# Kernel tuning notes

Measured on AMD Instinct MI355X. Metric: run time of the kernel, lower is better.

The kernel has to match this reference:

```python
"""One inference step (DEPTH=2 layers) of a YOCO-style hybrid streaming encoder.

Layer pattern: the first DEPTH//2 layers use a multi-scale causal pooling mixer (PoolFormer style),
the remaining layers use forgetting attention (FoX style) that reads ONE shared K/V / log-forget set
produced from the residual stream after the last pooling layer (including its SwiGLU FFN).
Every sub-layer is pre-RMSNorm + residual; attention uses per-head RMS QK-norm.

Inputs:
  x_prompt   (BATCH, SEQ, D_MODEL)              first SEQ frames of BATCH new streams (positions 0..SEQ-1)
  x_sample   (DEC_BATCH, DEC_SEQ, D_MODEL)      next frames of running streams (positions PAST_LEN..)
  state_pool (N_A_LAYERS, DEC_BATCH, POOL_HIST, D_MODEL)  last 15 normed pooling-input rows per pooling layer
  cache_k    (DEC_BATCH, PAST_LEN, N_HEADS, HEAD_DIM)     shared (QK-normed) keys of cached frames
  cache_v    (DEC_BATCH, PAST_LEN, N_HEADS, HEAD_DIM)     shared values of cached frames
  cache_logf (DEC_BATCH, PAST_LEN, N_HEADS)               per-row, per-head log forget values
  weights (see setup_inputs)

Returns the tuple
  (y_prompt        (BATCH, SEQ, D_MODEL),
   y_sample        (DEC_BATCH, DEC_SEQ, D_MODEL),
   pool_state_p    (N_A_LAYERS, BATCH, POOL_HIST, D_MODEL),
   pool_state_s    (N_A_LAYERS, DEC_BATCH, POOL_HIST, D_MODEL),
   k_prompt        (BATCH, SEQ, N_HEADS, HEAD_DIM),
   v_prompt        (BATCH, SEQ, N_HEADS, HEAD_DIM),
   logf_prompt     (BATCH, SEQ, N_HEADS),
   k_sample        (DEC_BATCH, DEC_SEQ, N_HEADS, HEAD_DIM),
   v_sample        (DEC_BATCH, DEC_SEQ, N_HEADS, HEAD_DIM),
   logf_sample     (DEC_BATCH, DEC_SEQ, N_HEADS))
"""
import jax, jax.numpy as jnp
from jax import lax

D_MODEL = 1024
BATCH = 16
SEQ = 4096
DEPTH = 2
DEC_BATCH = 16
DEC_SEQ = 64
PAST_LEN = 1024

N_A_LAYERS = DEPTH // 2
N_B_LAYERS = DEPTH - N_A_LAYERS
POOL_WINDOWS = (2, 4, 8, 16)
N_POOL_GROUPS = len(POOL_WINDOWS)
POOL_GROUP_WIDTH = D_MODEL // N_POOL_GROUPS
POOL_HIST = max(POOL_WINDOWS) - 1
HEAD_DIM = 64
N_HEADS = D_MODEL // HEAD_DIM
ATTN_WIDTH = N_HEADS * HEAD_DIM
D_FF = -(-8 * D_MODEL // (3 * 256)) * 256
Q_BLOCK = 128
RMS_EPS = 1e-6
NEG_INF = -1e30
FORGET_BIAS_INIT = 2.0


def rms_norm(x, g):
    xf = x.astype(jnp.float32)
    y = xf * lax.rsqrt(jnp.mean(xf * xf, axis=-1, keepdims=True) + RMS_EPS)
    return (y * g.astype(jnp.float32)).astype(x.dtype)


def swiglu_ffn(h, w_gate, w_up, w_down):
    return (jax.nn.silu(h @ w_gate) * (h @ w_up)) @ w_down


def pool_mixer(h, prev, pos0, w_groups, scale):
    '''h: (B,S,D) normed input; prev: (B,POOL_HIST,D) preceding normed rows (zeros if none).
    Group g: trailing mean over POOL_WINDOWS[g] frames (count of available frames) minus the frame,
    then per-group linear map; finally per-channel scale. Returns (out, new_state).'''
    S = h.shape[1]
    ext = jnp.concatenate([prev.astype(h.dtype), h], axis=1)
    cs = jnp.cumsum(ext.astype(jnp.float32), axis=1)
    cs = jnp.pad(cs, ((0, 0), (1, 0), (0, 0)))
    end = cs[:, POOL_HIST + 1:POOL_HIST + 1 + S]
    pos = pos0 + jnp.arange(S, dtype=jnp.int32)
    hf = h.astype(jnp.float32)
    outs = []
    for g, w in enumerate(POOL_WINDOWS):
        sl = slice(g * POOL_GROUP_WIDTH, (g + 1) * POOL_GROUP_WIDTH)
        start = cs[:, POOL_HIST + 1 - w:POOL_HIST + 1 - w + S, sl]
        cnt = jnp.minimum(pos + 1, w).astype(jnp.float32)[None, :, None]
        pooled = (end[..., sl] - start) / cnt - hf[..., sl]
        outs.append(jnp.einsum('bsc,cd->bsd', pooled, w_groups[g].astype(jnp.float32)))
    out = jnp.concatenate(outs, axis=-1) * scale.astype(jnp.float32)
    return out.astype(h.dtype), ext[:, -POOL_HIST:]


def shared_kv(x, g_kv, w_k, w_v, w_f, b_f, g_knorm):
    '''Shared key/value side of every forgetting-attention layer.'''
    B, S, _ = x.shape
    h = rms_norm(x, g_kv)
    k = rms_norm((h @ w_k).reshape(B, S, N_HEADS, HEAD_DIM), g_knorm)
    v = (h @ w_v).reshape(B, S, N_HEADS, HEAD_DIM)
    logf = jax.nn.log_sigmoid((h @ w_f + b_f).astype(jnp.float32))
    return k, v, logf


def fox_attend(q, dq, k, dk, v, q_pos, k_pos):
    '''q (B,Tq,H,Dh), dq (B,Tq,H) cumulative log-forget at queries; k,v (B,Tk,H,Dh), dk (B,Tk,H).
    logit[t,s] = q.k/sqrt(Dh) + (D[t] - D[s]) for s <= t.'''
    s = jnp.einsum('bqhd,bkhd->bhqk', q.astype(jnp.float32), k.astype(jnp.float32)) * (HEAD_DIM ** -0.5)
    s = s + (jnp.transpose(dq, (0, 2, 1))[..., :, None] - jnp.transpose(dk, (0, 2, 1))[..., None, :])
    mask = k_pos[None, :] <= q_pos[:, None]
    p = jax.nn.softmax(jnp.where(mask, s, NEG_INF), axis=-1)
    return jnp.einsum('bhqk,bkhd->bqhd', p, v.astype(jnp.float32))


def fox_prompt(q, k, v, logf):
    '''Full-sequence forgetting attention swept in Q_BLOCK-query blocks.'''
    B, S, H, Dh = q.shape
    d = jnp.cumsum(logf.astype(jnp.float32), axis=1)
    nblk = S // Q_BLOCK
    qb = q.reshape(B, nblk, Q_BLOCK, H, Dh).transpose(1, 0, 2, 3, 4)
    dqb = d.reshape(B, nblk, Q_BLOCK, H).transpose(1, 0, 2, 3)
    starts = jnp.arange(nblk, dtype=jnp.int32) * Q_BLOCK
    k_pos = jnp.arange(S, dtype=jnp.int32)

    def one_block(args):
        qi, dqi, st = args
        return fox_attend(qi, dqi, k, d, v, st + jnp.arange(Q_BLOCK, dtype=jnp.int32), k_pos)

    o = lax.map(one_block, (qb, dqb, starts))
    return o.transpose(1, 0, 2, 3, 4).reshape(B, S, H * Dh)


def fox_sample(q, k_all, v_all, logf_all, past):
    B, T, H, Dh = q.shape
    d = jnp.cumsum(logf_all.astype(jnp.float32), axis=1)
    k_pos = jnp.arange(past + T, dtype=jnp.int32)
    q_pos = past + jnp.arange(T, dtype=jnp.int32)
    o = fox_attend(q, d[:, past:], k_all, d, v_all, q_pos, k_pos)
    return o.reshape(B, T, H * Dh)


def setup_inputs(seed: int = 0) -> dict:
    key = jax.random.key(seed)
    ks = jax.random.split(key, 24)

    def nrm(k, shape, s):
        return jax.random.normal(k, shape, jnp.float32) * s

    return {
        'x_prompt': nrm(ks[0], (BATCH, SEQ, D_MODEL), 1.0),
        'x_sample': nrm(ks[1], (DEC_BATCH, DEC_SEQ, D_MODEL), 1.0),
        'state_pool': nrm(ks[2], (N_A_LAYERS, DEC_BATCH, POOL_HIST, D_MODEL), 1.0),
        'cache_k': nrm(ks[3], (DEC_BATCH, PAST_LEN, N_HEADS, HEAD_DIM), 1.0),
        'cache_v': nrm(ks[4], (DEC_BATCH, PAST_LEN, N_HEADS, HEAD_DIM), 1.0),
        'cache_logf': jax.nn.log_sigmoid(FORGET_BIAS_INIT + nrm(ks[5], (DEC_BATCH, PAST_LEN, N_HEADS), 1.0)),
        'g_mix': 1.0 + nrm(ks[6], (DEPTH, D_MODEL), 0.02),
        'g_ffn': 1.0 + nrm(ks[7], (DEPTH, D_MODEL), 0.02),
        'pool_w': nrm(ks[8], (N_A_LAYERS, N_POOL_GROUPS, POOL_GROUP_WIDTH, POOL_GROUP_WIDTH), POOL_GROUP_WIDTH ** -0.5),
        'pool_scale': 1.0 + nrm(ks[9], (N_A_LAYERS, D_MODEL), 0.02),
        'g_kv': 1.0 + nrm(ks[10], (D_MODEL,), 0.02),
        'w_k': nrm(ks[11], (D_MODEL, ATTN_WIDTH), D_MODEL ** -0.5),
        'w_v': nrm(ks[12], (D_MODEL, ATTN_WIDTH), D_MODEL ** -0.5),
        'w_f': nrm(ks[13], (D_MODEL, N_HEADS), D_MODEL ** -0.5),
        'b_f': FORGET_BIAS_INIT + nrm(ks[14], (N_HEADS,), 0.1),
        'g_knorm': 1.0 + nrm(ks[15], (HEAD_DIM,), 0.02),
        'w_q': nrm(ks[16], (N_B_LAYERS, D_MODEL, ATTN_WIDTH), D_MODEL ** -0.5),
        'g_qnorm': 1.0 + nrm(ks[17], (N_B_LAYERS, HEAD_DIM), 0.02),
        'w_o': nrm(ks[18], (N_B_LAYERS, ATTN_WIDTH, D_MODEL), ATTN_WIDTH ** -0.5),
        'w_gate': nrm(ks[19], (DEPTH, D_MODEL, D_FF), D_MODEL ** -0.5),
        'w_up': nrm(ks[20], (DEPTH, D_MODEL, D_FF), D_MODEL ** -0.5),
        'w_down': nrm(ks[21], (DEPTH, D_FF, D_MODEL), D_FF ** -0.5),
    }


def reference(x_prompt, x_sample, state_pool, cache_k, cache_v, cache_logf,
              g_mix, g_ffn, pool_w, pool_scale,
              g_kv, w_k, w_v, w_f, b_f, g_knorm,
              w_q, g_qnorm, w_o,
              w_gate, w_up, w_down):
    past = cache_k.shape[1]
    B, S, _ = x_prompt.shape
    Bs, Ss, _ = x_sample.shape
    xp, xs = x_prompt, x_sample
    pool_new_p, pool_new_s = [], []
    for l in range(DEPTH):
        if l < N_A_LAYERS:
            hp = rms_norm(xp, g_mix[l])
            hs = rms_norm(xs, g_mix[l])
            yp, stp = pool_mixer(hp, jnp.zeros((B, POOL_HIST, D_MODEL), hp.dtype), 0, pool_w[l], pool_scale[l])
            ys, sts = pool_mixer(hs, state_pool[l], past, pool_w[l], pool_scale[l])
            pool_new_p.append(stp)
            pool_new_s.append(sts)
            xp = xp + yp
            xs = xs + ys
        else:
            j = l - N_A_LAYERS
            if j == 0:
                k_p, v_p, logf_p = shared_kv(xp, g_kv, w_k, w_v, w_f, b_f, g_knorm)
                k_s, v_s, logf_s = shared_kv(xs, g_kv, w_k, w_v, w_f, b_f, g_knorm)
                k_all = jnp.concatenate([cache_k.astype(k_s.dtype), k_s], axis=1)
                v_all = jnp.concatenate([cache_v.astype(v_s.dtype), v_s], axis=1)
                logf_all = jnp.concatenate([cache_logf.astype(jnp.float32), logf_s], axis=1)
            hp = rms_norm(xp, g_mix[l])
            hs = rms_norm(xs, g_mix[l])
            qp = rms_norm((hp @ w_q[j]).reshape(B, S, N_HEADS, HEAD_DIM), g_qnorm[j])
            qs = rms_norm((hs @ w_q[j]).reshape(Bs, Ss, N_HEADS, HEAD_DIM), g_qnorm[j])
            op = fox_prompt(qp, k_p, v_p, logf_p).astype(xp.dtype)
            os_ = fox_sample(qs, k_all, v_all, logf_all, past).astype(xs.dtype)
            xp = xp + op @ w_o[j]
            xs = xs + os_ @ w_o[j]
        xp = xp + swiglu_ffn(rms_norm(xp, g_ffn[l]), w_gate[l], w_up[l], w_down[l])
        xs = xs + swiglu_ffn(rms_norm(xs, g_ffn[l]), w_gate[l], w_up[l], w_down[l])
    pool_state_p = jnp.stack(pool_new_p, axis=0)
    pool_state_s = jnp.stack(pool_new_s, axis=0)
    return (xp, xs, pool_state_p, pool_state_s, k_p, v_p, logf_p, k_s, v_s, logf_s)
```

## Files before the change

### kernel.hip

```cpp
#include <hip/hip_runtime.h>
#include <hip/hip_cooperative_groups.h>
#include <cstdio>
#include <cstdint>
namespace cg = cooperative_groups;
namespace pg8 {
#define PG8_LAS __attribute__((address_space(3)))
typedef unsigned short bf16_t;
typedef short bf16x8 __attribute__((ext_vector_type(8)));
typedef float f32x4 __attribute__((ext_vector_type(4)));
typedef unsigned u32x4 __attribute__((ext_vector_type(4)));
constexpr int BM = 256, BK = 64, HALF = 128, HTB = HALF * BK * 2  , STAGE_BYTES = 8 * HTB, NXCD = 8, WGM = 8;

__host__ __device__ __forceinline__ int lds_byte(int r, int c) { const int st = (r >> 4) * 2 + (c >> 5), rr = r & 15, cc = c & 31, ob = rr * 64 + cc * 2; return st * 1024 + (ob ^ (((ob >> 9) & 1) << 5)); }
__host__ __device__ __forceinline__ void stage_rc(int b, int& R, int& C) { const int st = b / 1024, sb = b % 1024, swz = sb ^ (((sb >> 9) & 1) << 5); R = (st >> 1) * 16 + swz / 64; C = (st & 1) * 32 + (swz % 64) / 2; }
__host__ __device__ __forceinline__ int perm32(int rho) { const int n = rho >> 4, i = rho & 15; return 8 * (i >> 2) + 4 * n + (i & 3); }

struct Unit { int pm, pn; };
struct Gemm { const bf16_t* A; const bf16_t* Bt; int M, N, K; int lda; int acol_pn; };

struct StaticOrder {
    int nM, nN, nwg, G, c;
    __host__ __device__ void init(int M, int N, int G_, int c_) { nM = M / BM; nN = N / BM; nwg = nM * nN; G = G_; c = c_; }
    __host__ __device__ bool next(int i, Unit& u) const {
        const long L = (long)i * G + c; if (L >= nwg) return false;
// ... 504 lines not shown
#undef WAIT_BAR
}

#define LAS __attribute__((address_space(3)))
typedef unsigned short bf16;
typedef unsigned v4u __attribute__((ext_vector_type(4)));
typedef unsigned v2u __attribute__((ext_vector_type(2)));
typedef float f32x4 __attribute__((ext_vector_type(4)));
typedef float f32x16 __attribute__((ext_vector_type(16)));
typedef short bf16x8 __attribute__((ext_vector_type(8)));

constexpr int MP = 65536, MS = 1024, MT = MP + MS, DMODEL = 1024, FF = 2816, SEQL = 4096, PAST = 1024, SSQ_ = 64, KVS = PAST + SSQ_;
constexpr float LOG2E = 1.4426950408889634f;
constexpr size_t MiB = 1u << 20;
constexpr size_t WS_WPOOL = 0, WS_WGU0 = 1 * MiB, WS_WGU1 = 12 * MiB, WS_WDN0 = 23 * MiB, WS_WDN1 = 29 * MiB, WS_WKVQ = 35 * MiB, WS_WO = 42 * MiB,
                 WS_RSTD = 44 * MiB, WS_SSQ = 45 * MiB, WS_DK2 = 50 * MiB, WS_DKS = 54 * MiB, WS_XB = 64 * MiB, WS_PB = 194 * MiB, WS_R1 = 324 * MiB,
                 WS_KB = WS_R1, WS_VB = WS_R1 + 130 * MiB, WS_QB = WS_R1 + 260 * MiB, WS_GN = 56 * MiB, WS_CTL = 57 * MiB, WS_KVQS = 58 * MiB, WS_END = WS_R1 + 390 * MiB;
constexpr int LDS_BYTES = 147456;
constexpr int DK_OFF = 86016;
static_assert(attn_body::ATTN_LDS_BYTES <= DK_OFF && DK_OFF + 16384 <= LDS_BYTES && pg8::STAGE_BYTES <= LDS_BYTES, "LDS map");

__device__ __forceinline__ float wave_sum(float v) {
#pragma unroll
    for (int o = 1; o < 64; o <<= 1) v += __shfl_xor(v, o);
    return v;
}
__device__ __forceinline__ float wave_max(float v) {
#pragma unroll
    for (int o = 1; o < 64; o <<= 1) v = fmaxf(v, __shfl_xor(v, o));
    return v;
}
__device__ __forceinline__ unsigned pk2(float lo, float hi) { return pg8::cvt_pk_bf16(lo, hi); }
__device__ __forceinline__ float bf2f(unsigned short b) { return __uint_as_float((unsigned)b << 16); }
__device__ __forceinline__ int crow(int r, int hi) { return (r & 3) + 8 * (r >> 2) + 4 * hi; }

struct RmOff { int off; __device__ __forceinline__ int operator()(int n) const { return off + n; } };
struct RmGU  { int up;  __device__ __forceinline__ int operator()(int n) const { return 256 * (n >> 7) + (n & 127) + up * 128; } };
struct RmKVQ { int base; __device__ __forceinline__ int operator()(int n) const { const int l = n & 255; return base + (n & ~255) + 128 * ((l >> 5) & 1) + 32 * (l >> 6) + (l & 31); } };

template <class RowMap> __device__ __forceinline__ void transpose_item(const float* W, int K, int N, bf16* WT, const RowMap rm, const float* kgain, const float* nscale, LAS float* scr, int item, int lane) {
    const int nblk = N / 32, kb = item / nblk, nb = item % nblk, k0 = 64 * kb, n0 = 32 * nb;
    const float ns = nscale ? nscale[n0 + (lane & 31)] : 1.f;
#pragma unroll 8
    for (int i = 0; i < 32; ++i) { const int kk = 2 * i + (lane >> 5); float v = W[(size_t)(k0 + kk) * N + n0 + (lane & 31)] * ns; if (kgain) v *= kgain[k0 + kk]; scr[kk * 33 + (lane & 31)] = v; }
    asm volatile("s_waitcnt lgkmcnt(0)" ::: "memory");
    const int c = lane & 7;
#pragma unroll
    for (int j = 0; j < 4; ++j) { const int n = (lane >> 3) + 8 * j; const LAS float* s = scr + (8 * c) * 33 + n;
        v4u o; o.x = pk2(s[0 * 33], s[1 * 33]); o.y = pk2(s[2 * 33], s[3 * 33]); o.z = pk2(s[4 * 33], s[5 * 33]); o.w = pk2(s[6 * 33], s[7 * 33]);
        *(v4u*)(WT + (size_t)rm(n0 + n) * K + k0 + 8 * c) = o; }
    asm volatile("s_waitcnt lgkmcnt(0)" ::: "memory");
}

#define XB_TMO      128
#define XB_XCNT(j)  (256  + 64 * (j))
#define XB_XSUB(j)  (1280 + 64 * (j))
#define XB_XGEN(j)  (2304 + 64 * (j))
#define XB_TOP      3328
#define XB_TOPGEN   3392
#define XCD_BAR_WORDS 3456
#define XB_SPIN_CAP (1u << 18)

__device__ __forceinline__ unsigned xb_ld(unsigned* p)              { return __hip_atomic_load(p, __ATOMIC_RELAXED, __HIP_MEMORY_SCOPE_AGENT); }
__device__ __forceinline__ unsigned xb_add(unsigned* p, unsigned v) { return __hip_atomic_fetch_add(p, v, __ATOMIC_RELAXED, __HIP_MEMORY_SCOPE_AGENT); }
__device__ __forceinline__ unsigned xb_xcc_id() { return (unsigned)__builtin_amdgcn_s_getreg((3 << 11) | 20) & 0xFu; }
#define XB_SPIN(cond, bar) do { unsigned _sp = 0; while (cond) { __builtin_amdgcn_s_sleep(1); \
    if ((++_sp & 255u) == 0u) { if (xb_ld(&(bar)[XB_TMO])) break; if (_sp > XB_SPIN_CAP) { atomicAdd(&(bar)[XB_TMO], 1u); break; } } } } while (0)

struct XcdBarrier {
    unsigned* bar; unsigned x;
    volatile LAS unsigned* st;
};

__device__ __forceinline__ XcdBarrier xcd_barrier_post(unsigned* bar, volatile LAS unsigned* st) {
    XcdBarrier b; b.bar = bar; b.x = xb_xcc_id(); b.st = st;
    if (threadIdx.x == 0) (void)xb_add(&bar[XB_XCNT(b.x)], 1u);
    return b;
}
__device__ __forceinline__ void xcd_barrier_complete(unsigned* bar, unsigned x, unsigned& nloc, unsigned& nx) {
    const unsigned G = gridDim.x * gridDim.y * gridDim.z;
    unsigned sum, cnt, mine, sp = 0u;
    for (;;) {
        sum = 0u; cnt = 0u; mine = 0u;
#pragma unroll
        for (unsigned j = 0; j < 16; ++j) { const unsigned c = xb_ld(&bar[XB_XCNT(j)]); sum += c; cnt += (c > 0u) ? 1u : 0u; mine = (j == x) ? c : mine; }
        if (sum == G) break;
        __builtin_amdgcn_s_sleep(1);
        if ((++sp & 255u) == 0u) { if (xb_ld(&bar[XB_TMO])) break; if (sp > XB_SPIN_CAP) { atomicAdd(&bar[XB_TMO], 1u); break; } }
    }
    nloc = mine > 0u ? mine : 1u; nx = cnt > 0u ? cnt : 1u;
}

__device__ __forceinline__ void xcd_barrier(const XcdBarrier& b) {
    asm volatile("s_waitcnt vmcnt(0)" ::: "memory");
    __syncthreads();
    if (threadIdx.x == 0) {
        unsigned* bar = b.bar;
        __builtin_amdgcn_s_waitcnt(0);
        unsigned nloc = b.st[0], nx = b.st[1];
        if (nloc == 0u) { xcd_barrier_complete(bar, b.x, nloc, nx); b.st[0] = nloc; b.st[1] = nx; }
        const unsigned old = xb_add(&bar[XB_XSUB(b.x)], 1u);
        const unsigned gen = old / nloc;
        if (old + 1u == (gen + 1u) * nloc) {
            __builtin_amdgcn_fence(__ATOMIC_RELEASE, "agent");
            asm volatile("s_waitcnt vmcnt(0)" ::: "memory");
            const unsigned og = xb_add(&bar[XB_TOP], 1u);
            const unsigned tg = og / nx;
            if (og + 1u == (tg + 1u) * nx) xb_add(&bar[XB_TOPGEN], 1u);
            else XB_SPIN(xb_ld(&bar[XB_TOPGEN]) == tg, bar);
            __builtin_amdgcn_fence(__ATOMIC_ACQUIRE, "agent");
            xb_add(&bar[XB_XGEN(b.x)], 1u);
            asm volatile("s_waitcnt vmcnt(0)" ::: "memory");
        } else {
            XB_SPIN(xb_ld(&bar[XB_XGEN(b.x)]) == gen, bar);
            __builtin_amdgcn_fence(__ATOMIC_ACQUIRE, "agent");
            asm volatile("s_waitcnt vmcnt(0)" ::: "memory");
        }
    }
    __syncthreads();
}

struct Args { const float* in[22]; float* out; unsigned char* ws; };
enum { I_XP = 0, I_XS, I_SP, I_CK, I_CV, I_CL, I_GMIX, I_GFFN, I_PW, I_PS, I_GKV, I_WK, I_WV, I_WF, I_BF, I_GKN, I_WQ, I_GQN, I_WO, I_WG, I_WU, I_WD };

template <int W> __device__ __forceinline__ void pool_item(const float* xb_, const float* rstd, const float* sp_, int t0, bool smp, f32x4 gm, bf16* pb_, float* ps_, int pst) {
    f32x4 halo[W - 1], mn[16];
    if (t0 > 0) {
#pragma unroll
        for (int i = 0; i < W - 1; ++i) { const int t = t0 - (W - 1) + i; halo[i] = (*(const f32x4*)(xb_ + (size_t)t * 1024) * rstd[t]) * gm; }
    } else if (smp) {
#pragma unroll
        for (int i = 0; i < W - 1; ++i) halo[i] = *(const f32x4*)(sp_ + (size_t)(15 - (W - 1) + i) * 1024);
    } else {
#pragma unroll
        for (int i = 0; i < W - 1; ++i) halo[i] = (f32x4){0.f, 0.f, 0.f, 0.f};
    }
#pragma unroll
    for (int r = 0; r < 16; ++r) mn[r] = (*(const f32x4*)(xb_ + (size_t)(t0 + r) * 1024) * rstd[t0 + r]) * gm;
    f32x4 s = {0.f, 0.f, 0.f, 0.f};
#pragma unroll
    for (int i = 0; i < W - 1; ++i) s += halo[i];
#pragma unroll
    for (int r = 0; r < 16; ++r) {
        const int t = t0 + r; s += mn[r];
        const int cnt = (smp || t + 1 >= W) ? W : t + 1;
        const f32x4 p = s * (1.0f / (float)cnt) - mn[r];
        v2u pw; pw.x = pk2(p[0], p[1]); pw.y = pk2(p[2], p[3]);
        *(v2u*)(pb_ + (size_t)r * 1024) = pw;
        if (t >= pst) *(f32x4*)(ps_ + (size_t)(t - pst) * 1024) = mn[r];
        s -= (r - (W - 1) >= 0) ? mn[r - (W - 1) >= 0 ? r - (W - 1) : 0] : halo[r < W - 1 ? r : 0];
    }
}

__device__ __forceinline__ void sample_attn(int b, int h, const float* ck, const float* cv, const bf16* KB, const bf16* VB, const bf16* QB, const float* dks, bf16* OB,
                                            LAS unsigned char* lds, int tid, int lane, int wid) {
    constexpr int RS = 144;
    LAS unsigned char* Ks = lds; LAS unsigned char* Vs = lds + 128 * RS; LAS float* comb = (LAS float*)(lds + 2 * 128 * RS);
    const int r32 = lane & 31, hi = lane >> 5, qh = wid & 1, kg = wid >> 1;
    const int qrow = MP + b * 64 + qh * 32 + r32;
    bf16x8 qf[4];
#pragma unroll
    for (int d0 = 0; d0 < 4; ++d0) qf[d0] = *(const bf16x8*)(QB + (size_t)qrow * 1024 + h * 64 + d0 * 16 + hi * 8);
    const int qpos = PAST + qh * 32 + r32; const float dq2 = dks[qpos];
    float m = -1e30f, l = 0.f; f32x16 o0 = {}, o1 = {};
    const int kk = tid >> 2, dseg = (tid & 3) * 16;
    f32x4 kr[4], vr[4];
#define SA_LOAD(c) do { const int j_ = 128 * (c) + kk; \
        if (j_ < PAST) { const f32x4* pk_ = (const f32x4*)(ck + (((size_t)b * PAST + j_) * 16 + h) * 64 + dseg); const f32x4* pv_ = (const f32x4*)(cv + (((size_t)b * PAST + j_) * 16 + h) * 64 + dseg); \
            _Pragma("unroll") for (int i_ = 0; i_ < 4; ++i_) { kr[i_] = pk_[i_]; vr[i_] = pv_[i_]; } } \
        else if (j_ < KVS) { const v4u* pk_ = (const v4u*)(KB + (size_t)(MP + b * 64 + j_ - PAST) * 1024 + h * 64 + dseg); const v4u* pv_ = (const v4u*)(VB + (size_t)(MP + b * 64 + j_ - PAST) * 1024 + h * 64 + dseg); \
            _Pragma("unroll") for (int i_ = 0; i_ < 2; ++i_) { const v4u a_ = pk_[i_], c_ = pv_[i_]; \
                kr[2 * i_] = (f32x4){__uint_as_float(a_.x << 16), __uint_as_float(a_.x & 0xffff0000u), __uint_as_float(a_.y << 16), __uint_as_float(a_.y & 0xffff0000u)}; \
                kr[2 * i_ + 1] = (f32x4){__uint_as_float(a_.z << 16), __uint_as_float(a_.z & 0xffff0000u), __uint_as_float(a_.w << 16), __uint_as_float(a_.w & 0xffff0000u)}; \
                vr[2 * i_] = (f32x4){__uint_as_float(c_.x << 16), __uint_as_float(c_.x & 0xffff0000u), __uint_as_float(c_.y << 16), __uint_as_float(c_.y & 0xffff0000u)}; \
                vr[2 * i_ + 1] = (f32x4){__uint_as_float(c_.z << 16), __uint_as_float(c_.z & 0xffff0000u), __uint_as_float(c_.w << 16), __uint_as_float(c_.w & 0xffff0000u)}; } } \
        else { _Pragma("unroll") for (int i_ = 0; i_ < 4; ++i_) { kr[i_] = (f32x4){0.f, 0.f, 0.f, 0.f}; vr[i_] = (f32x4){0.f, 0.f, 0.f, 0.f}; } } } while (0)
    SA_LOAD(0);
    for (int c = 0; c < 9; ++c) {
        __syncthreads();
        {
            v4u a, bq;
            a.x = pk2(kr[0][0], kr[0][1]); a.y = pk2(kr[0][2], kr[0][3]); a.z = pk2(kr[1][0], kr[1][1]); a.w = pk2(kr[1][2], kr[1][3]);
            bq.x = pk2(kr[2][0], kr[2][1]); bq.y = pk2(kr[2][2], kr[2][3]); bq.z = pk2(kr[3][0], kr[3][1]); bq.w = pk2(kr[3][2], kr[3][3]);
            *(LAS v4u*)(Ks + kk * RS + dseg * 2) = a; *(LAS v4u*)(Ks + kk * RS + dseg * 2 + 16) = bq;
            a.x = pk2(vr[0][0], vr[0][1]); a.y = pk2(vr[0][2], vr[0][3]); a.z = pk2(vr[1][0], vr[1][1]); a.w = pk2(vr[1][2], vr[1][3]);
            bq.x = pk2(vr[2][0], vr[2][1]); bq.y = pk2(vr[2][2], vr[2][3]); bq.z = pk2(vr[3][0], vr[3][1]); bq.w = pk2(vr[3][2], vr[3][3]);
            *(LAS v4u*)(Vs + kk * RS + dseg * 2) = a; *(LAS v4u*)(Vs + kk * RS + dseg * 2 + 16) = bq;
        }
        __syncthreads();
        if (c + 1 < 9) SA_LOAD(c + 1);
        const int kvb = 128 * c + 32 * kg;
        if (kvb < KVS) {
            f32x16 s = {};
#pragma unroll
            for (int d0 = 0; d0 < 4; ++d0) { const bf16x8 kf = *(const LAS bf16x8*)(Ks + (32 * kg + r32) * RS + (d0 * 16 + hi * 8) * 2); s = __builtin_amdgcn_mfma_f32_32x32x16_bf16(kf, qf[d0], s, 0, 0, 0); }
            float mx = -1e30f;
#pragma unroll
            for (int jj = 0; jj < 4; ++jj) { const f32x4 dk = *(const f32x4*)(dks + kvb + 8 * jj + 4 * hi);
#pragma unroll
                for (int e = 0; e < 4; ++e) { const int kv = kvb + 8 * jj + 4 * hi + e; float x = s[4 * jj + e] + dq2 - dk[e]; x = (kv > qpos) ? -1e30f : x; s[4 * jj + e] = x; mx = fmaxf(mx, x); } }
            mx = fmaxf(mx, __shfl_xor(mx, 32));
            const float mn = fmaxf(m, mx), alpha = __builtin_amdgcn_exp2f(m - mn); m = mn;
            float ps = 0.f;
#pragma unroll
            for (int r = 0; r < 16; ++r) { s[r] = __builtin_amdgcn_exp2f(s[r] - mn); ps += s[r]; }
            l = l * alpha + ps; o0 = o0 * alpha; o1 = o1 * alpha;
#pragma unroll
            for (int ks = 0; ks < 2; ++ks) {
                v4u pw; pw.x = pk2(s[8 * ks], s[8 * ks + 1]); pw.y = pk2(s[8 * ks + 2], s[8 * ks + 3]); pw.z = pk2(s[8 * ks + 4], s[8 * ks + 5]); pw.w = pk2(s[8 * ks + 6], s[8 * ks + 7]);
                const bf16x8 pb = __builtin_bit_cast(bf16x8, pw);
#pragma unroll
                for (int dh = 0; dh < 2; ++dh) { bf16x8 va;
#pragma unroll
                    for (int i = 0; i < 8; ++i) va[i] = *(const LAS short*)(Vs + (32 * kg + crow(8 * ks + i, hi)) * RS + (dh * 32 + r32) * 2);
                    if (dh == 0) o0 = __builtin_amdgcn_mfma_f32_32x32x16_bf16(va, pb, o0, 0, 0, 0); else o1 = __builtin_amdgcn_mfma_f32_32x32x16_bf16(va, pb, o1, 0, 0, 0); }
            }
        }
    }
#undef SA_LOAD
    l += __shfl_xor(l, 32);
    LAS float* cw = comb + wid * (32 * 66) + r32 * 66;
#pragma unroll
    for (int r = 0; r < 16; ++r) { cw[crow(r, hi)] = o0[r]; cw[32 + crow(r, hi)] = o1[r]; }
    if (hi == 0) { cw[64] = m; cw[65] = l; }
    __syncthreads();
    {
        const int q64 = tid >> 3, d8 = (tid & 7) * 8, qh2 = q64 >> 5, ql = q64 & 31;
        float M = -1e30f;
#pragma unroll
        for (int g = 0; g < 4; ++g) M = fmaxf(M, comb[(g * 2 + qh2) * (32 * 66) + ql * 66 + 64]);
        float den = 0.f, a8[8];
#pragma unroll
        for (int e = 0; e < 8; ++e) a8[e] = 0.f;
#pragma unroll
        for (int g = 0; g < 4; ++g) { const LAS float* base = comb + (g * 2 + qh2) * (32 * 66) + ql * 66; const float w = __builtin_amdgcn_exp2f(base[64] - M); den += w * base[65];
#pragma unroll
            for (int e = 0; e < 8; ++e) a8[e] += w * base[d8 + e]; }
        const float inv = 1.0f / den;
        v4u w; w.x = pk2(a8[0] * inv, a8[1] * inv); w.y = pk2(a8[2] * inv, a8[3] * inv); w.z = pk2(a8[4] * inv, a8[5] * inv); w.w = pk2(a8[6] * inv, a8[7] * inv);
        *(v4u*)(OB + (size_t)(MP + b * 64 + q64) * 1024 + h * 64 + d8) = w;
    }
    __syncthreads();
}

#ifndef PG_ALIGN
#define PG_ALIGN true
#endif
#ifndef PH_MASK
#define PH_MASK 0xFFFF
#endif
#define RUN(p) (((PH_MASK) >> (p)) & 1)
#ifndef REP_MASK
#define REP_MASK 0
#endif
#define NREP(p) (1 + (((REP_MASK) >> (p)) & 1))

__global__ void __launch_bounds__(512, 2) mega(Args a) {
    extern __shared__ __attribute__((aligned(16))) unsigned char lds_raw[];
    cg::grid_group grid = cg::this_grid();
    LAS unsigned char* lds = (LAS unsigned char*)lds_raw;
    const int G = gridDim.x;
    int vcu;
    {
        LAS int* vs = (LAS int*)(lds_raw + LDS_BYTES - 16);
        if (threadIdx.x == 0) {
            unsigned* cen = (unsigned*)(a.ws + WS_CTL);
            const unsigned xcc = (unsigned)__builtin_amdgcn_s_getreg((3 << 11) | 20) & 7u;
            const unsigned rank = __hip_atomic_fetch_add(cen + 64 * xcc, 1u, __ATOMIC_RELAXED, __HIP_MEMORY_SCOPE_AGENT);
            vs[0] = (G == 256 && rank < 32u) ? (int)(xcc + 8u * rank) : -1;
        }
        __syncthreads();
        vcu = __builtin_amdgcn_readfirstlane(vs[0]);
        if (threadIdx.x == 0) { vs[1] = 0; vs[2] = 0; }
        __syncthreads();
    }
#define PHASE_ENTER() int tid_o = threadIdx.x; asm volatile("" : "+v"(tid_o)); const int tid = tid_o, lane = tid & 63, wave = __builtin_amdgcn_readfirstlane(tid >> 6); (void)lane; (void)wave; \
    int bx_o = blockIdx.x; asm volatile("" : "+s"(bx_o)); const int bx = bx_o; size_t zo_ = 0; asm volatile("" : "+s"(zo_)); unsigned char* ws = a.ws + zo_; float* out = a.out + zo_; \
    const float* xp = a.in[I_XP]; const float* xs = a.in[I_XS]; (void)xp; (void)xs; \
    bf16* WPOOL = (bf16*)(ws + WS_WPOOL); bf16* WKVQ = (bf16*)(ws + WS_WKVQ); bf16* WOT = (bf16*)(ws + WS_WO); \
    float* RSTD = (float*)(ws + WS_RSTD); float* SSQ = (float*)(ws + WS_SSQ); float* DK2 = (float*)(ws + WS_DK2); float* DKS = (float*)(ws + WS_DKS); \
    bf16* XB = (bf16*)(ws + WS_XB); bf16* PB = (bf16*)(ws + WS_PB); bf16* OB = PB; bf16* ACT = (bf16*)(ws + WS_R1); \
    bf16* QB = (bf16*)(ws + WS_QB); bf16* KB = (bf16*)(ws + WS_KB); bf16* VB = (bf16*)(ws + WS_VB); \
    (void)WPOOL; (void)WKVQ; (void)WOT; (void)RSTD; (void)SSQ; (void)DK2; (void)DKS; (void)XB; (void)PB; (void)OB; (void)ACT; (void)QB; (void)KB; (void)VB;
    (void)xcd_barrier_post((unsigned*)(a.ws + WS_CTL + 4096), (volatile LAS unsigned*)(lds_raw + LDS_BYTES - 12));
#define GSYNC() do { size_t zb_ = 0; asm volatile("" : "+s"(zb_)); XcdBarrier xb_; xb_.bar = (unsigned*)(a.ws + WS_CTL + 4096) + zb_; xb_.x = xb_xcc_id(); xb_.st = (volatile LAS unsigned*)(lds_raw + LDS_BYTES - 12); xcd_barrier(xb_); } while (0)
#define GSYNC0() do { asm volatile("s_waitcnt vmcnt(0)" ::: "memory"); grid.sync(); __builtin_amdgcn_fence(__ATOMIC_ACQUIRE, "agent"); asm volatile("s_waitcnt vmcnt(0)" ::: "memory"); } while (0)

    grid.sync();
    for (int rep_ = 0; rep_ < NREP(0); ++rep_) { if (rep_) GSYNC(); PHASE_ENTER();
        LAS float* scr = (LAS float*)(lds + wave * 16384);
        const int gw = bx * 8 + wave, NGW = G * 8;
        constexpr int I_POOL = 4 * 32, I_GU = 16 * 88, I_DN = 44 * 32, I_SQ = 16 * 32;
        constexpr int NITEMS = I_POOL + 4 * I_GU + 2 * I_DN + 4 * I_SQ;
        for (int it = gw; it < NITEMS; it += NGW) {
            int r = it;
            if (r < I_POOL) { const int mtx = r >> 5; transpose_item(a.in[I_PW] + (size_t)mtx * 65536, 256, 256, WPOOL, RmOff{mtx * 256}, nullptr, a.in[I_PS] + mtx * 256, scr, r & 31, lane); continue; } r -= I_POOL;
            if (r < 4 * I_GU) { const int mtx = r / I_GU, l = mtx >> 1, up = mtx & 1; transpose_item((up ? a.in[I_WU] : a.in[I_WG]) + (size_t)l * 1024 * 2816, 1024, 2816, (bf16*)(ws + (l ? WS_WGU1 : WS_WGU0)), RmGU{up}, a.in[I_GFFN] + l * 1024, nullptr, scr, r % I_GU, lane); continue; } r -= 4 * I_GU;
            if (r < 2 * I_DN) { const int l = r / I_DN; transpose_item(a.in[I_WD] + (size_t)l * 2816 * 1024, 2816, 1024, (bf16*)(ws + (l ? WS_WDN1 : WS_WDN0)), RmOff{0}, nullptr, nullptr, scr, r % I_DN, lane); continue; } r -= 2 * I_DN;
            if (r < I_SQ) { transpose_item(a.in[I_WK], 1024, 1024, WKVQ, RmKVQ{0}, a.in[I_GKV], nullptr, scr, r, lane); continue; } r -= I_SQ;
            if (r < I_SQ) { transpose_item(a.in[I_WV], 1024, 1024, WKVQ, RmKVQ{1024}, a.in[I_GKV], nullptr, scr, r, lane); continue; } r -= I_SQ;
            if (r < I_SQ) { transpose_item(a.in[I_WQ], 1024, 1024, WKVQ, RmKVQ{2048}, a.in[I_GMIX] + 1024, nullptr, scr, r, lane); continue; } r -= I_SQ;
            transpose_item(a.in[I_WO], 1024, 1024, WOT, RmOff{0}, nullptr, nullptr, scr, r, lane);
        }
        const int gt = bx * 512 + tid, NT = G * 512;
        for (int i = gt; i < 16 * 1024; i += NT) { const int n = i >> 10, k = i & 1023; WKVQ[(size_t)(3072 + n) * 1024 + k] = (bf16)(pk2(a.in[I_WF][k * 16 + n] * a.in[I_GKV][k], 0.f) & 0xffffu); }
        if (gt < 192) ((float*)(ws + WS_GN))[gt] = gt < 64 ? a.in[I_GKN][gt] : gt < 128 ? 1.0f : a.in[I_GQN][gt - 128] * (0.125f * LOG2E);
        for (int i = gt; i < 240 * 1024 / 8; i += NT) ((v4u*)(WKVQ + (size_t)3088 * 1024))[i] = (v4u){0u, 0u, 0u, 0u};
        for (int m4 = gw; m4 < MT / 4; m4 += NGW) {
            const int m = 4 * (MT / 4 - 1 - m4);
            const f32x4* xr = (const f32x4*)(m < MP ? xp + (size_t)m * 1024 : xs + (size_t)(m - MP) * 1024) + lane; f32x4 v[4][4];
#pragma unroll
            for (int r = 0; r < 4; ++r)
#pragma unroll
                for (int j = 0; j < 4; ++j) v[r][j] = xr[256 * r + 64 * j];
            float s4[4];
#pragma unroll
            for (int r = 0; r < 4; ++r) { float s = 0.f;
#pragma unroll
                for (int j = 0; j < 4; ++j) s += (v[r][j][0] * v[r][j][0] + v[r][j][1] * v[r][j][1]) + (v[r][j][2] * v[r][j][2] + v[r][j][3] * v[r][j][3]);
                s4[r] = wave_sum(s); }
            if (lane == 0) *(f32x4*)(RSTD + m) = (f32x4){__builtin_amdgcn_rsqf(s4[0] * (1.0f / 1024.0f) + 1e-6f), __builtin_amdgcn_rsqf(s4[1] * (1.0f / 1024.0f) + 1e-6f),
                                                          __builtin_amdgcn_rsqf(s4[2] * (1.0f / 1024.0f) + 1e-6f), __builtin_amdgcn_rsqf(s4[3] * (1.0f / 1024.0f) + 1e-6f)};
        }
    }
    GSYNC();
    {
        const unsigned* cen = (const unsigned*)(a.ws + WS_CTL); bool okc = (G == 256);
#pragma unroll
        for (int x = 0; x < 8; ++x) okc = okc && (__hip_atomic_load(cen + 64 * x, __ATOMIC_RELAXED, __HIP_MEMORY_SCOPE_AGENT) == 32u);
        if (!okc) vcu = blockIdx.x;
    }

    for (int rep_ = 0; rep_ < NREP(1); ++rep_) { if (rep_) GSYNC(); PHASE_ENTER();
        const int half = tid >> 8, c4 = (tid & 255) * 4, grp = __builtin_amdgcn_readfirstlane(c4 >> 8);
        const f32x4 gm = *(const f32x4*)(a.in[I_GMIX] + c4);
        for (int item = bx * 2 + half; item < MT / 16; item += G * 2) {
            const int row0 = item * 16; const bool smp = row0 >= MP;
            int b, t0; if (smp) { const int rs = row0 - MP; b = rs >> 6; t0 = rs & 63; } else { b = row0 >> 12; t0 = row0 & 4095; }
            const int base = row0 - t0;
            const float* xb_ = (smp ? xs + (size_t)(base - MP) * 1024 : xp + (size_t)base * 1024) + c4;
            const float* sp_ = a.in[I_SP] + (size_t)b * 15 * 1024 + c4;
            float* ps_ = out + (smp ? pg8::O_PSS : pg8::O_PSP) + (size_t)b * 15 * 1024 + c4;
            bf16* pb_ = PB + (size_t)row0 * 1024 + c4;
            const int pst = smp ? 49 : 4081;
            if (grp == 0) pool_item<2>(xb_, RSTD + base, sp_, t0, smp, gm, pb_, ps_, pst);
            else if (grp == 1) pool_item<4>(xb_, RSTD + base, sp_, t0, smp, gm, pb_, ps_, pst);
            else if (grp == 2) pool_item<8>(xb_, RSTD + base, sp_, t0, smp, gm, pb_, ps_, pst);
            else pool_item<16>(xb_, RSTD + base, sp_, t0, smp, gm, pb_, ps_, pst);
        }
    }
    GSYNC();

    for (int rep_ = 0; rep_ < NREP(2); ++rep_) { if (rep_) GSYNC(); PHASE_ENTER();
        pg8::Gemm g{PB, WPOOL, MT, 1024, 256, 1024, 256}; pg8::StaticOrder S; S.init(MP, 1024, G, vcu);
        pg8::EpiRes<true, false, false> E{xp, xs, out, XB, SSQ, nullptr};
        pg8::gemm_phase<pg8::EpiRes<true, false, false>, pg8::StaticOrder, PG_ALIGN, true>(lds, g, S, E);
    }
    GSYNC();

    for (int l = 0; l < 2; ++l) {
        if (l == 1) {
            for (int rep_ = 0; rep_ < NREP(5); ++rep_) { if (rep_) GSYNC(); PHASE_ENTER();
                pg8::Gemm g{XB, WKVQ, MT, 3328, 1024, 1024, 0}; pg8::StaticOrder S; S.init(MP, 3328, G, vcu);
                pg8::EpiKVQ E{SSQ, (const float*)(ws + WS_GN), a.in[I_BF], out, KB, (size_t)(130 * MiB / 2)};
                pg8::gemm_phase<pg8::EpiKVQ, pg8::StaticOrder, PG_ALIGN, true>(lds, g, S, E);
            }
            GSYNC();
            for (int rep_ = 0; rep_ < NREP(7); ++rep_) { if (rep_) GSYNC(); PHASE_ENTER();
                const float mq = wave_max(fabsf(a.in[I_GQN][lane])), mk = wave_max(fabsf(a.in[I_GKN][lane]));
                const float lowc = -(0.125f * LOG2E * 64.f) * mq * mk;
                for (int u = bx; u < 256; u += G) {
                    const int b = u >> 4, h = u & 15;
                    {
                        const float* lp = out + pg8::O_LP + ((size_t)b * 4096 + 8 * tid) * 16 + h; float v[8];
#pragma unroll
                        for (int k = 0; k < 8; ++k) v[k] = lp[(size_t)k * 16];
#pragma unroll
                        for (int k = 1; k < 8; ++k) v[k] += v[k - 1];
                        float inc = v[7];
#pragma unroll
                        for (int o = 1; o < 64; o <<= 1) { const float t = __shfl_up(inc, o); if (lane >= o) inc += t; }
                        LAS float* wt = (LAS float*)(lds + DK_OFF + 16384);
                        if (lane == 63) wt[wave] = inc;
                        __syncthreads();
                        float pre = 0.f;
#pragma unroll
                        for (int w = 0; w < 8; ++w) pre += (w < wave) ? wt[w] : 0.f;
                        const float ex = pre + inc - v[7];
                        LAS f32x4* dstl = (LAS f32x4*)(lds + DK_OFF) + 2 * tid;
                        dstl[0] = (f32x4){(v[0] + ex) * LOG2E, (v[1] + ex) * LOG2E, (v[2] + ex) * LOG2E, (v[3] + ex) * LOG2E};
                        dstl[1] = (f32x4){(v[4] + ex) * LOG2E, (v[5] + ex) * LOG2E, (v[6] + ex) * LOG2E, (v[7] + ex) * LOG2E};
                    }
                    __syncthreads();
                    for (int qb = 15; qb >= 0; --qb) {
                        const LAS float* dl = (const LAS float*)(lds + DK_OFF);
                        const float thr = dl[256 * qb] - 2.f * lowc + 45.f;
                        const int jmax = 4 * qb;
                        const bool sk = (lane < jmax) && (dl[64 * lane + 63] > thr);
                        const int t0 = (int)__builtin_popcountll(__ballot(sk)) & ~1;
                        attn_body::attn_unit<8>(b, h, qb, (const attn_body::bf16*)QB, (const attn_body::bf16*)KB, (const attn_body::bf16*)VB, (attn_body::bf16*)OB, (char*)lds_raw,
                                                (const LAS float*)(lds + DK_OFF), lowc, t0);
                    }
                    __syncthreads();
                }
            }
            for (int rep_ = 0; rep_ < NREP(7); ++rep_) { if (rep_) GSYNC(); PHASE_ENTER();
                for (int u = bx; u < 256; u += G) {
                    {
                        const int b = u >> 4, h = u & 15; const float* ls = out + pg8::O_LS + (size_t)b * 64 * 16 + h; const float* cl = a.in[I_CL] + (size_t)b * 1024 * 16 + h; float v[4];
#pragma unroll
                        for (int k = 0; k < 4; ++k) { const int j = 4 * tid + k; v[k] = j < PAST ? cl[(size_t)j * 16] : (j < KVS ? ls[(size_t)(j - PAST) * 16] : 0.f); }
#pragma unroll
                        for (int k = 1; k < 4; ++k) v[k] += v[k - 1];
                        float inc = v[3];
#pragma unroll
                        for (int o = 1; o < 64; o <<= 1) { const float t = __shfl_up(inc, o); if (lane >= o) inc += t; }
                        LAS float* wt = (LAS float*)(lds + DK_OFF + 16384);
                        if (lane == 63) wt[wave] = inc;
                        __syncthreads();
                        float pre = 0.f;
#pragma unroll
                        for (int w = 0; w < 8; ++w) pre += (w < wave) ? wt[w] : 0.f;
                        const float ex = pre + inc - v[3];
                        if (4 * tid < KVS) *(f32x4*)(DKS + (size_t)u * KVS + 4 * tid) = (f32x4){(v[0] + ex) * LOG2E, (v[1] + ex) * LOG2E, (v[2] + ex) * LOG2E, (v[3] + ex) * LOG2E};
                        asm volatile("s_waitcnt vmcnt(0)" ::: "memory"); __syncthreads();
                    }
                    sample_attn(u >> 4, u & 15, a.in[I_CK], a.in[I_CV], (bf16*)(ws + WS_KVQS) - (size_t)MP * 1024, (bf16*)(ws + WS_KVQS + 2 * MiB) - (size_t)MP * 1024, (bf16*)(ws + WS_KVQS + 4 * MiB) - (size_t)MP * 1024, DKS + (size_t)u * KVS, OB, lds, tid, lane, wave);
                }
            }
            GSYNC();
            for (int rep_ = 0; rep_ < NREP(8); ++rep_) { if (rep_) GSYNC(); PHASE_ENTER();
                pg8::Gemm g{OB, WOT, MT, 1024, 1024, 1024, 0}; pg8::StaticOrder S; S.init(MP, 1024, G, vcu);
                pg8::EpiRes<true, true, false> E{out, out + (size_t)MP * 1024, out, XB, SSQ, nullptr};
                pg8::gemm_phase<pg8::EpiRes<true, true, false>, pg8::StaticOrder, PG_ALIGN, true>(lds, g, S, E);
            }
            GSYNC();
        }
#define SROLE_NB(v) ((v) < 16 ? 0 : (v) < 104 ? 2 : (v) < 120 ? 5 : ((v) < 172 && l == 0) ? 9 : 0)
        {
            PHASE_ENTER();
            pg8::Gemm g{XB, (bf16*)(ws + (l ? WS_WGU1 : WS_WGU0)), MT, 5632, 1024, 1024, 0}; pg8::StaticOrder base; base.init(MP, 5632, G, vcu);
            pg8::EpiGU E{SSQ, ACT};
            pg8::RangeOrder S{base, 0, SROLE_NB(vcu), -1, 0};
            pg8::gemm_phase<pg8::EpiGU, pg8::RangeOrder, PG_ALIGN, true>(lds, g, S, E);
        }
        if (vcu < 120 || (vcu < 172 && l == 0)) {
            PHASE_ENTER();
            int role, sidx;
            if (vcu < 16) { role = 1; sidx = vcu; } else if (vcu < 104) { role = 2; sidx = vcu - 16; } else if (vcu < 120) { role = 3; sidx = vcu - 104; } else { role = 4; sidx = vcu - 120; }
            unsigned* cnt = (unsigned*)(ws + WS_CTL + 32768) + l * 256;
            if (role > 1) {
                if (tid == 0) { const unsigned need = role == 3 ? 88u : 16u; unsigned sp = 0;
                    while (__hip_atomic_load(cnt + 64 * (role - 2), __ATOMIC_RELAXED, __HIP_MEMORY_SCOPE_AGENT) < need && ++sp < (1u << 22)) __builtin_amdgcn_s_sleep(2);
                    __builtin_amdgcn_fence(__ATOMIC_ACQUIRE, "agent"); asm volatile("s_waitcnt vmcnt(0)" ::: "memory"); }
                __syncthreads();
            }
            if (role == 1) {
                pg8::OneUnit S1{256 + (sidx >> 2), sidx & 3};
                if (l) { pg8::Gemm g2{OB, WOT, MT, 1024, 1024, 1024, 0}; pg8::EpiRes<true, true, false> E3{xp, xs, out, XB, SSQ, nullptr}; pg8::gemm_phase<pg8::EpiRes<true, true, false>, pg8::OneUnit, PG_ALIGN, true>(lds, g2, S1, E3); }
                else { pg8::Gemm g2{PB, WPOOL, MT, 1024, 256, 1024, 256}; pg8::EpiRes<true, false, false> E2{xp, xs, out, XB, SSQ, nullptr}; pg8::gemm_phase<pg8::EpiRes<true, false, false>, pg8::OneUnit, PG_ALIGN, true>(lds, g2, S1, E2); }
            } else if (role == 2) {
                pg8::Gemm g2{XB, (bf16*)(ws + (l ? WS_WGU1 : WS_WGU0)), MT, 5632, 1024, 1024, 0}; pg8::EpiGU E2{SSQ, ACT};
                pg8::OneUnit S1{256 + sidx / 22, sidx % 22};
                pg8::gemm_phase<pg8::EpiGU, pg8::OneUnit, PG_ALIGN, true>(lds, g2, S1, E2);
            } else if (role == 3) {
                pg8::Gemm g2{ACT, (bf16*)(ws + (l ? WS_WDN1 : WS_WDN0)), MT, 1024, 2816, 2816, 0}; pg8::OneUnit S1{256 + (sidx >> 2), sidx & 3};
                pg8::EpiRes<true, true, true> E2{out, out + (size_t)MP * 1024, out, XB, SSQ, nullptr};
                pg8::gemm_phase<pg8::EpiRes<true, true, true>, pg8::OneUnit, PG_ALIGN, true>(lds, g2, S1, E2);
            } else {
                pg8::Gemm g2{XB, WKVQ, MT, 3328, 1024, 1024, 0}; pg8::OneUnit S1{256 + sidx / 13, sidx % 13};
                pg8::EpiKVQ E2{SSQ, (const float*)(ws + WS_GN), a.in[I_BF], out, (bf16*)(ws + WS_KVQS) - (size_t)MP * 1024, (size_t)(2 * MiB / 2)};
                pg8::gemm_phase<pg8::EpiKVQ, pg8::OneUnit, PG_ALIGN, true>(lds, g2, S1, E2);
            }
            asm volatile("s_waitcnt vmcnt(0)" ::: "memory"); __syncthreads();
            if (tid == 0) { __builtin_amdgcn_fence(__ATOMIC_RELEASE, "agent"); asm volatile("s_waitcnt vmcnt(0)" ::: "memory");
                __hip_atomic_fetch_add(cnt + 64 * (role - 1), 1u, __ATOMIC_RELAXED, __HIP_MEMORY_SCOPE_AGENT); }
        }
        {
            PHASE_ENTER();
            pg8::Gemm g{XB, (bf16*)(ws + (l ? WS_WGU1 : WS_WGU0)), MT, 5632, 1024, 1024, 0}; pg8::StaticOrder base; base.init(MP, 5632, G, vcu);
            pg8::EpiGU E{SSQ, ACT};
            const bool dns = vcu >= 104 && vcu < 120, tk = vcu >= 172 && vcu < 188;
            pg8::RangeOrder S{base, SROLE_NB(vcu), dns ? 21 : 22, tk ? vcu - 172 + 104 : -1, 21};
            pg8::gemm_phase<pg8::EpiGU, pg8::RangeOrder, PG_ALIGN, true>(lds, g, S, E);
        }
#undef SROLE_NB
        GSYNC();
        for (int rep_ = 0; rep_ < NREP(4); ++rep_) { if (rep_) GSYNC(); PHASE_ENTER();
            pg8::Gemm g{ACT, (bf16*)(ws + (l ? WS_WDN1 : WS_WDN0)), MT, 1024, 2816, 2816, 0}; pg8::StaticOrder S; S.init(MP, 1024, G, vcu);
            if (l == 0) { pg8::EpiRes<true, true, false> E{out, out + (size_t)MP * 1024, out, XB, SSQ, nullptr}; pg8::gemm_phase<pg8::EpiRes<true, true, false>, pg8::StaticOrder, PG_ALIGN, true>(lds, g, S, E); }
            else { pg8::EpiRes<false, true, true> E{out, out + (size_t)MP * 1024, out, XB, nullptr, nullptr}; pg8::gemm_phase<pg8::EpiRes<false, true, true>, pg8::StaticOrder, PG_ALIGN, true>(lds, g, S, E); }
        }
        if (l == 0) GSYNC();
    }
}

extern "C" void kernel_launch(void* const* d_in, const int* in_sizes, int n_in, void* d_out, int out_size, void* d_ws, size_t ws_size, hipStream_t stream) {
    static int grid = 0;
    if (grid == 0) {
        if (n_in != 22 || (size_t)out_size != pg8::O_END || ws_size < WS_END) { fprintf(stderr, "kernel_launch: unexpected shapes: n_in %d out %d ws %zu (need %zu)\n", n_in, out_size, ws_size, (size_t)WS_END); grid = -1; return; }
        int dev = 0, cus = 0, per_cu = 0;
        (void)hipGetDevice(&dev); (void)hipDeviceGetAttribute(&cus, hipDeviceAttributeMultiprocessorCount, dev);
        if (hipFuncSetAttribute((const void*)mega, hipFuncAttributeMaxDynamicSharedMemorySize, LDS_BYTES) != hipSuccess) fprintf(stderr, "kernel_launch: hipFuncSetAttribute failed\n");
        if (hipOccupancyMaxActiveBlocksPerMultiprocessor(&per_cu, (const void*)mega, 512, LDS_BYTES) != hipSuccess || per_cu < 1) { fprintf(stderr, "kernel_launch: occupancy query says %d\n", per_cu); per_cu = 1; }
// ... 14 lines not shown
```

Measured before the change: 3.724 ms.

## Fuse RMS statistics into pooling phase and process rows in sequential runs

Removes the separate per-row RMS pass and its grid-wide sync. The pooling phase now computes each row's rstd on the fly through an LDS reduction across the four waves of a half-block. Prompt rows are walked in 128-row runs so the previous 16 normalized rows are carried in registers instead of re-reading the halo. Each step adds a __syncthreads, and the first chunk of every run is loaded twice.

```diff
diff --git a/kernel.hip b/kernel.hip
--- a/kernel.hip
+++ b/kernel.hip
@@ -680,6 +680,22 @@
     }
 }
 
+template <int W> __device__ __forceinline__ void pool_step(const f32x4 (&prev)[16], const f32x4 (&mn)[16], int t0, bool smp, bf16* pb_, float* ps_, int pst) {
+    f32x4 s = {0.f, 0.f, 0.f, 0.f};
+#pragma unroll
+    for (int i = 0; i < W - 1; ++i) s += prev[16 - (W - 1) + i];
+#pragma unroll
+    for (int r = 0; r < 16; ++r) {
+        const int t = t0 + r; s += mn[r];
+        const int cnt = (smp || t + 1 >= W) ? W : t + 1;
+        const f32x4 p = s * (1.0f / (float)cnt) - mn[r];
+        v2u pw; pw.x = pk2(p[0], p[1]); pw.y = pk2(p[2], p[3]);
+        *(v2u*)(pb_ + (size_t)r * 1024) = pw;
+        if (t >= pst) *(f32x4*)(ps_ + (size_t)(t - pst) * 1024) = mn[r];
+        s -= (r - (W - 1) >= 0) ? mn[r - (W - 1) >= 0 ? r - (W - 1) : 0] : prev[(16 - (W - 1) + r) < 16 ? (16 - (W - 1) + r) : 0];
+    }
+}
+
 __device__ __forceinline__ void sample_attn(int b, int h, const float* ck, const float* cv, const bf16* KB, const bf16* VB, const bf16* QB, const float* dks, bf16* OB,
                                             LAS unsigned char* lds, int tid, int lane, int wid) {
     constexpr int RS = 144;
@@ -834,22 +850,65 @@
         for (int i = gt; i < 16 * 1024; i += NT) { const int n = i >> 10, k = i & 1023; WKVQ[(size_t)(3072 + n) * 1024 + k] = (bf16)(pk2(a.in[I_WF][k * 16 + n] * a.in[I_GKV][k], 0.f) & 0xffffu); }
         if (gt < 192) ((float*)(ws + WS_GN))[gt] = gt < 64 ? a.in[I_GKN][gt] : gt < 128 ? 1.0f : a.in[I_GQN][gt - 128] * (0.125f * LOG2E);
         for (int i = gt; i < 240 * 1024 / 8; i += NT) ((v4u*)(WKVQ + (size_t)3088 * 1024))[i] = (v4u){0u, 0u, 0u, 0u};
-        for (int m4 = gw; m4 < MT / 4; m4 += NGW) {
-            const int m = 4 * (MT / 4 - 1 - m4);
-            const f32x4* xr = (const f32x4*)(m < MP ? xp + (size_t)m * 1024 : xs + (size_t)(m - MP) * 1024) + lane; f32x4 v[4][4];
-#pragma unroll
-            for (int r = 0; r < 4; ++r)
-#pragma unroll
-                for (int j = 0; j < 4; ++j) v[r][j] = xr[256 * r + 64 * j];
-            float s4[4];
-#pragma unroll
-            for (int r = 0; r < 4; ++r) { float s = 0.f;
-#pragma unroll
-                for (int j = 0; j < 4; ++j) s += (v[r][j][0] * v[r][j][0] + v[r][j][1] * v[r][j][1]) + (v[r][j][2] * v[r][j][2] + v[r][j][3] * v[r][j][3]);
-                s4[r] = wave_sum(s); }
-            if (lane == 0) *(f32x4*)(RSTD + m) = (f32x4){__builtin_amdgcn_rsqf(s4[0] * (1.0f / 1024.0f) + 1e-6f), __builtin_amdgcn_rsqf(s4[1] * (1.0f / 1024.0f) + 1e-6f),
-                                                          __builtin_amdgcn_rsqf(s4[2] * (1.0f / 1024.0f) + 1e-6f), __builtin_amdgcn_rsqf(s4[3] * (1.0f / 1024.0f) + 1e-6f)};
-        }
+    }
+    __syncthreads();
+
+    for (int rep_ = 0; rep_ < NREP(1); ++rep_) { if (rep_) GSYNC(); PHASE_ENTER();
+        const int half = tid >> 8, c4 = (tid & 255) * 4, grp = __builtin_amdgcn_readfirstlane(c4 >> 8), wq = (tid >> 6) & 3;
+        const f32x4 gm = *(const f32x4*)(a.in[I_GMIX] + c4);
+        LAS float* redb = (LAS float*)lds + half * 64; int par = 0;
+        f32x4 prev[16], raw[16]; float rs[16];
+#define P1_LOAD(src, t_first) do { _Pragma("unroll") for (int r_ = 0; r_ < 16; ++r_) raw[r_] = *(const f32x4*)((src) + (size_t)((t_first) + r_) * 1024); } while (0)
+#define P1_RSTD(valid) do { float ss_[16]; \
+            _Pragma("unroll") for (int r_ = 0; r_ < 16; ++r_) { const f32x4 v_ = raw[r_]; ss_[r_] = (valid) ? wave_sum((v_[0] * v_[0] + v_[1] * v_[1]) + (v_[2] * v_[2] + v_[3] * v_[3])) : 0.f; } \
+            LAS float* red_ = redb + par * 128; par ^= 1; \
+            if (lane == 0) { _Pragma("unroll") for (int r_ = 0; r_ < 16; r_ += 4) *(LAS f32x4*)(red_ + wq * 16 + r_) = (f32x4){ss_[r_], ss_[r_ + 1], ss_[r_ + 2], ss_[r_ + 3]}; } \
+            __syncthreads(); \
+            _Pragma("unroll") for (int r_ = 0; r_ < 16; ++r_) rs[r_] = __builtin_amdgcn_rsqf(((red_[r_] + red_[16 + r_]) + (red_[32 + r_] + red_[48 + r_])) * (1.0f / 1024.0f) + 1e-6f); } while (0)
+#define P1_STEP(t0_, smp_, pb_, ps_, pst_) do { if (grp == 0) pool_step<2>(prev, raw, t0_, smp_, pb_, ps_, pst_); else if (grp == 1) pool_step<4>(prev, raw, t0_, smp_, pb_, ps_, pst_); \
+            else if (grp == 2) pool_step<8>(prev, raw, t0_, smp_, pb_, ps_, pst_); else pool_step<16>(prev, raw, t0_, smp_, pb_, ps_, pst_); } while (0)
+        for (int run = bx * 2 + half; run < 512; run += G * 2) {
+            const int row0 = run * 128, b = row0 >> 12, tr = row0 & 4095;
+            const float* xb_ = xp + (size_t)(row0 - tr) * 1024 + c4;
+            float* ps_ = out + pg8::O_PSP + (size_t)b * 15 * 1024 + c4;
+            if (tr > 0) P1_LOAD(xb_, tr - 16);
+            P1_RSTD(tr > 0);
+#pragma unroll
+            for (int r = 0; r < 16; ++r) prev[r] = (tr > 0) ? (raw[r] * rs[r]) * gm : (f32x4){0.f, 0.f, 0.f, 0.f};
+            for (int st = 0; st < 8; ++st) {
+                const int t0 = tr + 16 * st;
+                P1_LOAD(xb_, t0);
+                P1_RSTD(true);
+#pragma unroll
+                for (int r = 0; r < 16; ++r) raw[r] = (raw[r] * rs[r]) * gm;
+                P1_STEP(t0, false, PB + (size_t)(row0 + 16 * st) * 1024 + c4, ps_, 4081);
+#pragma unroll
+                for (int r = 0; r < 16; ++r) prev[r] = raw[r];
+            }
+        }
+        for (int si = bx * 2 + half; si < 64; si += G * 2) {
+            const int b = si >> 2, t0 = 16 * (si & 3);
+            const float* xb_ = xs + (size_t)b * 64 * 1024 + c4;
+            const float* sp_ = a.in[I_SP] + (size_t)b * 15 * 1024 + c4;
+            if (t0 > 0) P1_LOAD(xb_, t0 - 16);
+            P1_RSTD(t0 > 0);
+            if (t0 > 0) {
+#pragma unroll
+                for (int r = 0; r < 16; ++r) prev[r] = (raw[r] * rs[r]) * gm;
+            } else {
+                prev[0] = (f32x4){0.f, 0.f, 0.f, 0.f};
+#pragma unroll
+                for (int r = 1; r < 16; ++r) prev[r] = *(const f32x4*)(sp_ + (size_t)(r - 1) * 1024);
+            }
+            P1_LOAD(xb_, t0);
+            P1_RSTD(true);
+#pragma unroll
+            for (int r = 0; r < 16; ++r) raw[r] = (raw[r] * rs[r]) * gm;
+            P1_STEP(t0, true, PB + (size_t)(MP + 16 * si) * 1024 + c4, out + pg8::O_PSS + (size_t)b * 15 * 1024 + c4, 49);
+        }
+#undef P1_LOAD
+#undef P1_RSTD
+#undef P1_STEP
     }
     GSYNC();
     {
@@ -858,26 +917,6 @@
         for (int x = 0; x < 8; ++x) okc = okc && (__hip_atomic_load(cen + 64 * x, __ATOMIC_RELAXED, __HIP_MEMORY_SCOPE_AGENT) == 32u);
         if (!okc) vcu = blockIdx.x;
     }
-
-    for (int rep_ = 0; rep_ < NREP(1); ++rep_) { if (rep_) GSYNC(); PHASE_ENTER();
-        const int half = tid >> 8, c4 = (tid & 255) * 4, grp = __builtin_amdgcn_readfirstlane(c4 >> 8);
-        const f32x4 gm = *(const f32x4*)(a.in[I_GMIX] + c4);
-        for (int item = bx * 2 + half; item < MT / 16; item += G * 2) {
-            const int row0 = item * 16; const bool smp = row0 >= MP;
-            int b, t0; if (smp) { const int rs = row0 - MP; b = rs >> 6; t0 = rs & 63; } else { b = row0 >> 12; t0 = row0 & 4095; }
-            const int base = row0 - t0;
-            const float* xb_ = (smp ? xs + (size_t)(base - MP) * 1024 : xp + (size_t)base * 1024) + c4;
-            const float* sp_ = a.in[I_SP] + (size_t)b * 15 * 1024 + c4;
-            float* ps_ = out + (smp ? pg8::O_PSS : pg8::O_PSP) + (size_t)b * 15 * 1024 + c4;
-            bf16* pb_ = PB + (size_t)row0 * 1024 + c4;
-            const int pst = smp ? 49 : 4081;
-            if (grp == 0) pool_item<2>(xb_, RSTD + base, sp_, t0, smp, gm, pb_, ps_, pst);
-            else if (grp == 1) pool_item<4>(xb_, RSTD + base, sp_, t0, smp, gm, pb_, ps_, pst);
-            else if (grp == 2) pool_item<8>(xb_, RSTD + base, sp_, t0, smp, gm, pb_, ps_, pst);
-            else pool_item<16>(xb_, RSTD + base, sp_, t0, smp, gm, pb_, ps_, pst);
-        }
-    }
-    GSYNC();
 
     for (int rep_ = 0; rep_ < NREP(2); ++rep_) { if (rep_) GSYNC(); PHASE_ENTER();
         pg8::Gemm g{PB, WPOOL, MT, 1024, 256, 1024, 256}; pg8::StaticOrder S; S.init(MP, 1024, G, vcu);
```

Measured after the change: 3.690 ms. Within noise of the previous version (-0.9%).
